# Kernel tuning notes

Hardware: AMD Instinct MI355X
Metric: run time of the kernel (lower is better)

## Reference

```python
"""Two consecutive layers of a hybrid parallel-head-group backbone for a diffusion / flow-matching generator over latent tokens.

Inputs:
  x      (BATCH, SEQ, D_MODEL)      noisy latent tokens (flattened GRID_W-wide latent grid)
  c      (BATCH, D_MODEL)           per-sample conditioning (timestep + pooled condition)
  ctx    (BATCH, CTX_LEN, D_MODEL)  context tokens, an un-noised prefix passing through the same layers
  c_ctx  (D_MODEL,)                 learned constant modulation vector for context tokens
  per-layer weights stacked over DEPTH (see setup_inputs)
Output:
  (BATCH, SEQ, D_MODEL) latent stream after DEPTH layers.

Each layer: adaLN modulation (shift, scale, gate) -> one combined input projection whose columns are
partitioned among three head groups [short gated conv | differential attention with 2-D axial rotary |
multi-scale pooling], each with its own SiLU gate path -> concatenation -> one output projection ->
DeepNorm post-LayerNorm residual x <- LN(alpha * x + gate * out).
"""
import math
import jax, jax.numpy as jnp
from jax import lax
import numpy as np

D_MODEL = 2048
BATCH = 4
SEQ = 4096
DEPTH = 2

GRID_W = 64
CTX_LEN = 256
D_MIX = D_MODEL
D_CONV = D_MIX // 4
D_ATTN = D_MIX // 2
D_POOL = D_MIX // 4
N_HEADS = 8
V_DIM = D_ATTN // N_HEADS
QK_DIM = V_DIM // 2
ATTN_SCALE = QK_DIM ** -0.5
Q_BLOCK = 128
CONV_W = 3
POOL_WINDOWS = (2, 4, 8, 16)
N_POOL_GROUPS = 4
POOL_GROUP = D_POOL // N_POOL_GROUPS
ROPE_THETA = 10000.0
LN_EPS = 1e-5
RMS_EPS = 1e-5
DEEPNORM_ALPHA = (2 * DEPTH) ** 0.25
DEEPNORM_BETA = (8 * DEPTH) ** -0.25
SPLIT_SIZES = (D_CONV, D_CONV, D_CONV, D_CONV, D_ATTN, D_ATTN, D_ATTN, D_ATTN, D_POOL, D_POOL)
SPLIT_POINTS = tuple(int(s) for s in np.cumsum(SPLIT_SIZES)[:-1])
D_IN = sum(SPLIT_SIZES)
ATT_K_OFF = 4 * D_CONV + D_ATTN
ATT_V_END = 4 * D_CONV + 3 * D_ATTN


def _layernorm(x, g, b):
    xf = x.astype(jnp.float32)
    mu = jnp.mean(xf, axis=-1, keepdims=True)
    var = jnp.mean(jnp.square(xf - mu), axis=-1, keepdims=True)
    return ((xf - mu) * lax.rsqrt(var + LN_EPS) * g + b).astype(x.dtype)


def _qk_heads(t):
    return t.reshape(t.shape[0], t.shape[1], N_HEADS, 2, QK_DIM)


def _v_heads(t):
    return t.reshape(t.shape[0], t.shape[1], N_HEADS, V_DIM)


def _rope_axial(x, rows, cols):
    half = QK_DIM // 2
    n = half // 2
    inv = ROPE_THETA ** (-jnp.arange(n, dtype=jnp.float32) / n)

    def rot(v, pos):
        ang = pos.astype(jnp.float32)[:, None] * inv
        cos = jnp.cos(ang)[None, :, None, None, :]
        sin = jnp.sin(ang)[None, :, None, None, :]
        v1, v2 = v[..., :n], v[..., n:]
        return jnp.concatenate([v1 * cos - v2 * sin, v1 * sin + v2 * cos], axis=-1)

    xf = x.astype(jnp.float32)
    return jnp.concatenate([rot(xf[..., :half], rows), rot(xf[..., half:], cols)], axis=-1).astype(x.dtype)


def _diff_attn(qb, k_all, v_all, lam):
    s = jnp.einsum('bqhid,bkhid->bhiqk', qb.astype(jnp.float32) * ATTN_SCALE, k_all.astype(jnp.float32))
    p = jax.nn.softmax(s, axis=-1)
    a = p[:, :, 0] - lam * p[:, :, 1]
    return jnp.einsum('bhqk,bkhe->bqhe', a.astype(v_all.dtype), v_all)


def _diff_subln(o, g, lam_init):
    of = o.astype(jnp.float32)
    y = of * lax.rsqrt(jnp.mean(jnp.square(of), axis=-1, keepdims=True) + RMS_EPS) * g * (1.0 - lam_init)
    return y.reshape(o.shape[0], o.shape[1], D_ATTN).astype(o.dtype)


def _short_conv(u, b_gate, c_gate, g, w):
    v = c_gate * u
    T = u.shape[1]
    vp = jnp.pad(v, ((0, 0), (1, 1), (0, 0)))
    y = vp[:, :T] * w[0] + vp[:, 1:T + 1] * w[1] + vp[:, 2:] * w[2]
    return jax.nn.silu(g) * (b_gate * y)


def _multiscale_pool(u, g, pool_w_l, pool_scale_l):
    B, T, _ = u.shape
    ug = u.reshape(B, T, N_POOL_GROUPS, POOL_GROUP).astype(jnp.float32)
    csum = jnp.concatenate([jnp.zeros_like(ug[:, :1]), jnp.cumsum(ug, axis=1)], axis=1)
    t = jnp.arange(T)
    diffs = []
    for gi, w in enumerate(POOL_WINDOWS):
        lo = jnp.clip(t - w // 2, 0, T)
        hi = jnp.clip(t + w - w // 2, 0, T)
        mean = (csum[:, hi, gi] - csum[:, lo, gi]) / (hi - lo).astype(jnp.float32)[None, :, None]
        diffs.append(mean - ug[:, :, gi])
    d = jnp.stack(diffs, axis=2).astype(u.dtype)
    y = jnp.einsum('btgc,gcd->btgd', d, pool_w_l).reshape(B, T, D_POOL) * pool_scale_l
    return jax.nn.silu(g) * y


def _mix_output(parts, att, lam_init, conv_w_l, subln_g_l, pool_w_l, pool_scale_l, w_out_l):
    cu, cb, cc, cg, _q, _k, _v, ag, pu, pg = parts
    y_conv = _short_conv(cu, cb, cc, cg, conv_w_l)
    y_attn = jax.nn.silu(ag) * _diff_subln(att, subln_g_l, lam_init)
    y_pool = _multiscale_pool(pu, pg, pool_w_l, pool_scale_l)
    return jnp.concatenate([y_conv, y_attn, y_pool], axis=-1) @ w_out_l


def setup_inputs(seed: int = 0) -> dict:
    key = jax.random.key(seed)
    ks = jax.random.split(key, 18)
    f32 = jnp.float32

    def nrm(k, shape, s):
        return s * jax.random.normal(k, shape, f32)

    return {
        'x': nrm(ks[0], (BATCH, SEQ, D_MODEL), 1.0),
        'c': nrm(ks[1], (BATCH, D_MODEL), 1.0),
        'ctx': nrm(ks[2], (BATCH, CTX_LEN, D_MODEL), 1.0),
        'c_ctx': nrm(ks[3], (D_MODEL,), 1.0),
        'w_mod': nrm(ks[4], (DEPTH, D_MODEL, 3 * D_MODEL), 0.5 * D_MODEL ** -0.5),
        'b_mod': nrm(ks[5], (DEPTH, 3 * D_MODEL), 0.02),
        'w_in': nrm(ks[6], (DEPTH, D_MODEL, D_IN), D_MODEL ** -0.5),
        'conv_w': nrm(ks[7], (DEPTH, CONV_W, D_CONV), CONV_W ** -0.5),
        'lam_q1': nrm(ks[8], (DEPTH, QK_DIM), 0.1),
        'lam_k1': nrm(ks[9], (DEPTH, QK_DIM), 0.1),
        'lam_q2': nrm(ks[10], (DEPTH, QK_DIM), 0.1),
        'lam_k2': nrm(ks[11], (DEPTH, QK_DIM), 0.1),
        'subln_g': 1.0 + nrm(ks[12], (DEPTH, V_DIM), 0.02),
        'pool_w': nrm(ks[13], (DEPTH, N_POOL_GROUPS, POOL_GROUP, POOL_GROUP), POOL_GROUP ** -0.5),
        'pool_scale': 1.0 + nrm(ks[14], (DEPTH, D_POOL), 0.02),
        'w_out': nrm(ks[15], (DEPTH, D_MIX, D_MODEL), DEEPNORM_BETA * D_MIX ** -0.5),
        'ln_g': 1.0 + nrm(ks[16], (DEPTH, D_MODEL), 0.02),
        'ln_b': nrm(ks[17], (DEPTH, D_MODEL), 0.02),
    }


def reference(x, c, ctx, c_ctx, w_mod, b_mod, w_in, conv_w, lam_q1, lam_k1, lam_q2, lam_k2,
              subln_g, pool_w, pool_scale, w_out, ln_g, ln_b):
    B, L, _ = x.shape
    ROWS = L // GRID_W
    rows = jnp.repeat(jnp.arange(ROWS, dtype=jnp.int32), GRID_W)
    cols = jnp.broadcast_to(jnp.arange(GRID_W, dtype=jnp.int32)[None, :], (ROWS, GRID_W)).reshape(-1)
    n_blk = L // Q_BLOCK
    xl, xc = x, ctx
    for l in range(DEPTH):
        last = l == DEPTH - 1
        sh_l, sc_l, g_l = jnp.split(jax.nn.silu(c) @ w_mod[l] + b_mod[l], 3, axis=-1)
        sh_c, sc_c, g_c = jnp.split(jax.nn.silu(c_ctx) @ w_mod[l] + b_mod[l], 3, axis=-1)
        hl = xl * (1.0 + sc_l[:, None, :]) + sh_l[:, None, :]
        hc = xc * (1.0 + sc_c) + sh_c
        lam_init = 0.8 - 0.6 * math.exp(-0.3 * l)
        lam = (jnp.exp(jnp.sum(lam_q1[l].astype(jnp.float32) * lam_k1[l].astype(jnp.float32)))
               - jnp.exp(jnp.sum(lam_q2[l].astype(jnp.float32) * lam_k2[l].astype(jnp.float32)))
               + lam_init)
        parts_l = jnp.split(hl @ w_in[l], SPLIT_POINTS, axis=-1)
        ql = _rope_axial(_qk_heads(parts_l[4]), rows, cols)
        kl = _rope_axial(_qk_heads(parts_l[5]), rows, cols)
        vl = _v_heads(parts_l[6])
        if last:
            kc, vc = jnp.split(hc @ w_in[l][:, ATT_K_OFF:ATT_V_END], 2, axis=-1)
            parts_c = None
        else:
            parts_c = jnp.split(hc @ w_in[l], SPLIT_POINTS, axis=-1)
            kc, vc = parts_c[5], parts_c[6]
        kc = _qk_heads(kc)
        vc = _v_heads(vc)
        k_all = jnp.concatenate([kc, kl], axis=1)
        v_all = jnp.concatenate([vc, vl], axis=1)
        q_blocks = ql.reshape(B, n_blk, Q_BLOCK, N_HEADS, 2, QK_DIM).swapaxes(0, 1)
        att_l = lax.map(lambda qb: _diff_attn(qb, k_all, v_all, lam), q_blocks)
        att_l = att_l.swapaxes(0, 1).reshape(B, L, N_HEADS, V_DIM)
        out_l = _mix_output(parts_l, att_l, lam_init, conv_w[l], subln_g[l], pool_w[l], pool_scale[l], w_out[l])
        xl_new = _layernorm(DEEPNORM_ALPHA * xl + g_l[:, None, :] * out_l, ln_g[l], ln_b[l])
        if not last:
            att_c = _diff_attn(_qk_heads(parts_c[4]), kc, vc, lam)
            out_c = _mix_output(parts_c, att_c, lam_init, conv_w[l], subln_g[l], pool_w[l], pool_scale[l], w_out[l])
            xc = _layernorm(DEEPNORM_ALPHA * xc + g_c * out_c, ln_g[l], ln_b[l])
        xl = xl_new
    return xl
```

## Files before the change

### kernel.hip

```cpp
#include <hip/hip_runtime.h>
#include <hip/hip_cooperative_groups.h>
#include <cstdio>
#include <cstdint>
namespace cg = cooperative_groups;
__device__ __forceinline__ int otid() { int t = threadIdx.x; asm volatile("" : "+v"(t)); return t; }
namespace pg8 {
#define PG8_LAS __attribute__((address_space(3)))
typedef unsigned short bf16_t;
typedef short bf16x8 __attribute__((ext_vector_type(8)));
typedef float f32x4 __attribute__((ext_vector_type(4)));
typedef unsigned u32x4 __attribute__((ext_vector_type(4)));
constexpr int BM = 256, BK = 64, HALF = 128, HTB = HALF * BK * 2  , STAGE_BYTES = 8 * HTB, NXCD = 8, WGM = 8;

__host__ __device__ __forceinline__ int lds_byte(int r, int c) { const int st = (r >> 4) * 2 + (c >> 5), rr = r & 15, cc = c & 31, ob = rr * 64 + cc * 2; return st * 1024 + (ob ^ (((ob >> 9) & 1) << 5)); }
__host__ __device__ __forceinline__ void stage_rc(int b, int& R, int& C) { const int st = b / 1024, sb = b % 1024, swz = sb ^ (((sb >> 9) & 1) << 5); R = (st >> 1) * 16 + swz / 64; C = (st & 1) * 32 + (swz % 64) / 2; }
__host__ __device__ __forceinline__ int perm32(int rho) { const int n = rho >> 4, i = rho & 15; return 8 * (i >> 2) + 4 * n + (i & 3); }

struct Unit { int pm, pn; };
struct Gemm { const bf16_t* A; const bf16_t* Bt; int M, N, K; };

struct StaticOrder {
    int nM, nN, nwg, G, c;
    __host__ __device__ void init(int M, int N, int G_, int c_) { nM = M / BM; nN = N / BM; nwg = nM * nN; G = G_; c = c_; }
    __host__ __device__ bool next(int i, Unit& u) const {
// ... 194 lines not shown
    float* MODP = (float*)(p.ws + OFF_MODP);
#pragma unroll
    for (int r = 0; r < 5; ++r) { const int k = kq * 512 + tid; const float v = (r < 4) ? p.c[r * DM + k] : p.c_ctx[k]; s[r * 512 + tid] = silu_f(v); }
    __syncthreads();
    const int kl = tid >> 5, c4 = tid & 31;
    const float* W = p.w_mod + (size_t)l * DM * 6144 + (size_t)(kq * 512) * 6144 + cgp * 128 + c4 * 4;
    f32x4 acc[5];
#pragma unroll
    for (int r = 0; r < 5; ++r) acc[r] = (f32x4){0.f, 0.f, 0.f, 0.f};
#pragma unroll 4
    for (int i = 0; i < 32; ++i) { const int k = kl + 16 * i; const f32x4 w = *(const f32x4*)(W + (size_t)k * 6144);
#pragma unroll
        for (int r = 0; r < 5; ++r) { const float sv = s[r * 512 + k]; acc[r] += w * sv; } }
#pragma unroll
    for (int r = 0; r < 5; ++r) { LAS float* q = red + (kl * 5 + r) * 128 + c4 * 4; q[0] = acc[r][0]; q[1] = acc[r][1]; q[2] = acc[r][2]; q[3] = acc[r][3]; }
    __syncthreads();
    for (int o = tid; o < 640; o += NTHREADS) { const int r = o >> 7, cc = o & 127; float sum = 0.f;
#pragma unroll
        for (int k2 = 0; k2 < 16; ++k2) sum += red[(k2 * 5 + r) * 128 + cc];
        MODP[(size_t)((l * 4 + kq) * 5 + r) * 6144 + cgp * 128 + cc] = sum; }
    __syncthreads();
}

constexpr int N_GEMV = 384, N_TIN = 3584, N_TOUT = 1024, N_TPOOL = 32;
constexpr int IT_TIN = N_GEMV, IT_TOUT = IT_TIN + 2 * N_TIN, IT_TPOOL = IT_TOUT + 2 * N_TOUT, IT_ROPE = IT_TPOOL + N_TPOOL, N_ITEMS0 = IT_ROPE + 1;

__device__ __forceinline__ void phase0(const Params& p, LAS unsigned char* lds) {
    LAS float* fl = (LAS float*)lds;
    for (int it = blockIdx.x; it < N_ITEMS0; it += gridDim.x) {
        if (it < IT_TIN) gemv_item(p, it, fl);
        else if (it < IT_TOUT) { const int q = it - IT_TIN, l = q / N_TIN, t = q % N_TIN, tk = t / 112, tn = t % 112;
            transpose_tile(p.w_in + (size_t)l * DM * DIN, DM, DIN, (bf16_t*)(p.ws + OFF_WTIN) + (size_t)l * DIN * DM, tk * 64, tn * 64, (tn * 64 >= C_Q && tn * 64 < C_V), fl); }
        else if (it < IT_TPOOL) { const int q = it - IT_TOUT, l = q / N_TOUT, t = q % N_TOUT, tk = t / 32, tn = t % 32;
            transpose_tile(p.w_out + (size_t)l * DM * DM, DM, DM, (bf16_t*)(p.ws + OFF_WTOUT) + (size_t)l * DM * DM, tk * 64, tn * 64, false, fl); }
        else if (it < IT_ROPE) { const int q = it - IT_TPOOL, mtx = q >> 2, tk = (q >> 1) & 1, tn = q & 1;
            transpose_tile(p.pool_w + (size_t)mtx * 128 * 128, 128, 128, (bf16_t*)(p.ws + OFF_PWT) + (size_t)mtx * 128 * 128, tk * 64, tn * 64, false, fl); }
        else { float* rope = (float*)(p.ws + OFF_ROPE);
            for (int e = otid(); e < 1024; e += NTHREADS) { const int pos = e >> 4, i = e & 15;
                const float inv = exp2f(-(float)i * 0.830482023721841f);
                const float ang = (float)pos * inv; float sn, cs; sincosf(ang, &sn, &cs);
                rope[2 * e] = cs; rope[2 * e + 1] = sn; } }
    }
}

__device__ __forceinline__ void phase_mod0(const Params& p) {
    const int tid = otid(), G = gridDim.x, blk = blockIdx.x;
    const float* MODP = (const float*)(p.ws + OFF_MODP); float* MODF = (float*)(p.ws + OFF_MODF);
    bf16_t* H = (bf16_t*)(p.ws + OFF_HY);
    for (int idx = blk * NTHREADS + tid; idx < 2 * 5 * 6144; idx += G * NTHREADS) {
        const int l = idx / 30720, rem = idx % 30720, r = rem / 6144, n = rem % 6144; float v = p.b_mod[l * 6144 + n];
#pragma unroll
        for (int kq = 0; kq < 4; ++kq) v += MODP[(size_t)((l * 4 + kq) * 5 + r) * 6144 + n];
        MODF[idx] = v; }
    const int per = (MROWS + G - 1) / G; int r0 = blk * per, r1 = r0 + per; if (r1 > MROWS) r1 = MROWS;
    const int col = 4 * tid;
    while (r0 < r1) {
        const int b = r0 < NLAT ? r0 / SEQ : 4; int rend = r0 < NLAT ? (b + 1) * SEQ : MROWS; if (rend > r1) rend = r1;
        f32x4 sh = *(const f32x4*)(p.b_mod + col), sc = *(const f32x4*)(p.b_mod + 2048 + col);
#pragma unroll
// ... 66 lines not shown
                    const f32x4 z0 = x0 * ALPHA + g0 * acc[ai][bj][m][0], z1 = x1 * ALPHA + g1 * acc[ai][bj][m][1];
                    *(f32x4*)(orow + col0) = z0; *(f32x4*)(orow + col0 + 4) = z1; } }
    }
};

namespace att {
constexpr int SHM_V = 16384, SHM_K = 8192, NSLOT = 3;
constexpr int LDS_K = 0, LDS_V = NSLOT * SHM_K, LDS_WS = LDS_V + NSLOT * SHM_V, LDS_TOTAL = LDS_WS + 8 * 64 * 4;
constexpr float THRL = 8.f;
#define KSW(row, chunk) ((row) * 128 + ((((chunk) ^ (((row) >> 1) & 7))) << 4))
#define SBAR() __builtin_amdgcn_sched_barrier(0)
__device__ __forceinline__ int crow(int r, int hi) { return (r & 3) + 8 * (r >> 2) + 4 * hi; }
__device__ __forceinline__ unsigned cvtpk(float lo, float hi) { unsigned r; asm volatile("v_cvt_pk_bf16_f32 %0, %1, %2" : "=v"(r) : "v"(lo), "v"(hi)); return r; }

__device__ __forceinline__ float max3f(float a, float b, float c) { float r; asm("v_max3_f32 %0, %1, %2, %3" : "=v"(r) : "v"(a), "v"(b), "v"(c)); return r; }
template <bool FIRST, int VAR = 0>
__device__ __forceinline__ void partialSM(f32x16& p0, f32x16& p1, float& mref) {
    if (FIRST) {
        float pmax = max3f(p0[0], p0[1], p1[0]); pmax = max3f(pmax, p1[1], p0[2]);
#pragma unroll
        for (int r = 2; r < 16; r += 2) { pmax = max3f(pmax, p1[r], p1[r + 1]); if (r + 2 < 16) pmax = max3f(pmax, p0[r + 1], p0[r + 2]); else pmax = fmaxf(pmax, p0[r + 1]); }
        { auto rr = __builtin_amdgcn_permlane32_swap(__float_as_uint(pmax), __float_as_uint(pmax), false, false);
          pmax = fmaxf(__uint_as_float(rr[0]), __uint_as_float(rr[1])); }
        mref = pmax;
    }
    const float mn = mref;
#pragma unroll
    for (int r = 0; r < 16; ++r) p0[r] = (VAR & 1) ? (p0[r] - mn) * 0.001f : __builtin_amdgcn_exp2f(p0[r] - mn);
}
template <int VAR = 0>
__device__ __forceinline__ float finishSM(f32x16& p0, f32x16& p1, float& mref, float& l_reg, bf16x8& pa0, bf16x8& pa1, bf16x8& pa2, bf16x8& pa3) {
    const float mn = mref;
#pragma unroll
    for (int r = 0; r < 16; ++r) p1[r] = (VAR & 1) ? (p1[r] - mn) * 0.001f : __builtin_amdgcn_exp2f(p1[r] - mn);
    float ps = 0;
#pragma unroll
    for (int r = 0; r < 16; ++r) ps += p0[r];
#pragma unroll
    for (int r = 0; r < 16; ++r) ps += p1[r];
    { auto rr = __builtin_amdgcn_permlane32_swap(__float_as_uint(ps), __float_as_uint(ps), false, false);
      ps = __uint_as_float(rr[0]) + __uint_as_float(rr[1]); }
    float f = 1.f;
    if (__builtin_expect(__any(ps > 16777216.f), 0)) {
        if (ps > 16777216.f) { const int e = ((__float_as_uint(ps) >> 23) & 0xff) - 127; f = __uint_as_float((unsigned)(127 - e) << 23); mref += (float)e; }
#pragma unroll
        for (int r = 0; r < 16; ++r) { p0[r] *= f; p1[r] *= f; }
        ps *= f; l_reg *= f;
    }
    l_reg += ps;
#define PK4(P, BASE, OUT) do { unsigned a0 = cvtpk(P[BASE + 0], P[BASE + 1]), a1 = cvtpk(P[BASE + 2], P[BASE + 3]);   \
    unsigned b0 = cvtpk(P[BASE + 4], P[BASE + 5]), b1 = cvtpk(P[BASE + 6], P[BASE + 7]);                              \
    auto r0 = __builtin_amdgcn_permlane32_swap(a0, b0, false, false); auto r1 = __builtin_amdgcn_permlane32_swap(a1, b1, false, false); \
    u32x4 w = {r0[0], r1[0], r0[1], r1[1]}; OUT = *reinterpret_cast<bf16x8*>(&w); } while (0)
    PK4(p0, 0, pa0); PK4(p0, 8, pa1); PK4(p1, 0, pa2); PK4(p1, 8, pa3);
#undef PK4
    return f;
}
__device__ __forceinline__ void qkt(f32x16& p0, f32x16& p1, const LAS char* Ks, const bf16x8* qr, int r32, int hi) {
#pragma unroll
    for (int d0 = 0; d0 < 4; ++d0) { const int ch = d0 * 2 + hi;
        bf16x8 b0 = *(const LAS bf16x8*)(Ks + KSW(r32, ch));
        bf16x8 b1 = *(const LAS bf16x8*)(Ks + KSW(32 + r32, ch));
        if (d0 == 0) { p0 = __builtin_amdgcn_mfma_f32_32x32x16_bf16(b0, qr[0], f32x16{}, 0, 0, 0); p1 = __builtin_amdgcn_mfma_f32_32x32x16_bf16(b1, qr[0], f32x16{}, 0, 0, 0); }
        else { p0 = __builtin_amdgcn_mfma_f32_32x32x16_bf16(b0, qr[d0], p0, 0, 0, 0); p1 = __builtin_amdgcn_mfma_f32_32x32x16_bf16(b1, qr[d0], p1, 0, 0, 0); } }
}
__device__ __forceinline__ int v_st(int k, int c) { const int kk = (k & ~0xC) | ((k & 4) << 1) | ((k & 8) >> 1); return ((kk >> 3) * 4 + (c >> 5)) * 512 + ((kk & 7) * 32 + (c & 31)) * 2; }
__device__ __forceinline__ int v_rd_base(int lane) { return ((lane & 3) << 3) | (((lane >> 2) & 3) << 6) | (((lane >> 4) & 1) << 5) | (((lane >> 5) & 1) << 8); }
constexpr int v_rd_off(int d0, int ks, int half) { return d0 * 512 + ks * 4096 + half * 2048; }
template <int OFF> __device__ __forceinline__ s16x4 tr_read(int vb) {
    s16x4 r; asm volatile("ds_read_b64_tr_b16 %0, %1 offset:%2" : "=&v"(r) : "v"(vb), "i"(OFF) : "memory"); return r;
}
#define RD8(D0, X) const s16x4 X##0 = tr_read<v_rd_off(D0, 0, 0)>(vb), X##1 = tr_read<v_rd_off(D0, 0, 1)>(vb), X##2 = tr_read<v_rd_off(D0, 1, 0)>(vb), X##3 = tr_read<v_rd_off(D0, 1, 1)>(vb), \
    X##4 = tr_read<v_rd_off(D0, 2, 0)>(vb), X##5 = tr_read<v_rd_off(D0, 2, 1)>(vb), X##6 = tr_read<v_rd_off(D0, 3, 0)>(vb), X##7 = tr_read<v_rd_off(D0, 3, 1)>(vb)
#define WDEP(N, X) s16x4 X##w0 = X##0, X##w1 = X##1, X##w2 = X##2, X##w3 = X##3, X##w4 = X##4, X##w5 = X##5, X##w6 = X##6, X##w7 = X##7; \
    asm volatile("s_waitcnt lgkmcnt(" #N ")" : "+v"(X##w0), "+v"(X##w1), "+v"(X##w2), "+v"(X##w3), "+v"(X##w4), "+v"(X##w5), "+v"(X##w6), "+v"(X##w7) :: "memory")
#define PKV(L, H) (bf16x8){L[0], L[1], L[2], L[3], H[0], H[1], H[2], H[3]}
#define MM4(od, X) od = __builtin_amdgcn_mfma_f32_32x32x16_bf16(pa0, PKV(X##w0, X##w1), od, 0, 0, 0); od = __builtin_amdgcn_mfma_f32_32x32x16_bf16(pa1, PKV(X##w2, X##w3), od, 0, 0, 0); \
    od = __builtin_amdgcn_mfma_f32_32x32x16_bf16(pa2, PKV(X##w4, X##w5), od, 0, 0, 0); od = __builtin_amdgcn_mfma_f32_32x32x16_bf16(pa3, PKV(X##w6, X##w7), od, 0, 0, 0)
__device__ __forceinline__ void pv_d0(f32x16* o, int vb, bf16x8 pa0, bf16x8 pa1, bf16x8 pa2, bf16x8 pa3) {
    RD8(0, a);
    RD8(1, b); WDEP(8, a); MM4(o[0], a);
    RD8(2, c); WDEP(8, b); MM4(o[1], b);
    RD8(3, d); WDEP(8, c); MM4(o[2], c);
    WDEP(0, d); MM4(o[3], d);
}
#undef RD8
#undef WDEP
#undef PKV
#undef MM4

template <int VAR>
__device__ __forceinline__ void attn_map(const bf16_t* __restrict__ Qw, const bf16_t* __restrict__ Kc, const bf16_t* __restrict__ Vc, int ctx_row0, int lat_row0, int nct, int NT,
                                         LAS char* lds, f32x16 (&o)[4], float& l_out) {
    const int tid = otid(), wid = __builtin_amdgcn_readfirstlane(tid >> 6), lane = tid & 63, r32 = lane & 31, hi = lane >> 5;
    LAS char* V_lds = lds + LDS_V; LAS char* K_lds = lds + LDS_K;
    LAS float* ws = (LAS float*)(lds + LDS_WS) + wid * 64; LAS float* al_l = ws + 32;
    float m_reg = 0.f, l_reg = 0;
#pragma unroll
    for (int d = 0; d < 4; ++d) o[d] = f32x16{};
    const int krow = wid * 8 + (lane >> 3), kchunk = (lane & 7) ^ ((krow >> 1) & 7);
    const bf16_t* ksrc = Kc + (size_t)krow * DIN + kchunk * 8;
    const int kk = wid * 8 + ((lane & 31) >> 2), kkey = (kk & ~0xC) | ((kk & 4) << 1) | ((kk & 8) >> 1);
    const bf16_t* vsrc0 = Vc + (size_t)kkey * DIN + hi * 32 + (lane & 3) * 8;
    const int vb0 = (int)(uintptr_t)V_lds + v_rd_base(lane);
#define KROW(t) (((t) < nct) ? (ctx_row0 + (t) * 64) : (lat_row0 + ((t) - nct) * 64))
#define DMA(t, slot) do { const size_t ro_ = (size_t)KROW(t) * DIN; \
    __builtin_amdgcn_global_load_lds((const unsigned*)(ksrc + ro_), (LAS unsigned*)(K_lds + (slot) * SHM_K + wid * 1024), 16, 0, 0); \
    __builtin_amdgcn_global_load_lds((const unsigned*)(vsrc0 + ro_), (LAS unsigned*)(V_lds + (slot) * SHM_V + wid * 2048), 16, 0, 0); \
    __builtin_amdgcn_global_load_lds((const unsigned*)(vsrc0 + ro_ + 64), (LAS unsigned*)(V_lds + (slot) * SHM_V + wid * 2048 + 1024), 16, 0, 0); } while (0)
#define WAIT_BAR(N) asm volatile("s_waitcnt vmcnt(" #N ") lgkmcnt(0)\n\ts_barrier" ::: "memory")
#define RESC(a) do { if (__any((a) < 1.f)) { if (hi == 0) al_l[r32] = (a); asm volatile("s_waitcnt lgkmcnt(0)" ::: "memory"); \
    _Pragma("unroll") for (int d = 0; d < 4; ++d) _Pragma("unroll") for (int r = 0; r < 16; ++r) o[d][r] *= al_l[crow(r, hi)]; } } while (0)
#define STEP(C0, C1, alC, P0, P1, alP, t, GD) do { WAIT_BAR(0); \
    if (GD && !(VAR & 2)) { DMA((t) + 1, sn); } SBAR(); \
    qkt(C0, C1, K_lds + sc_ * SHM_K, qr, r32, hi); \
    { const float f_ = finishSM<VAR>(P0, P1, m_reg, l_reg, pa0, pa1, pa2, pa3); RESC(f_); } SBAR(); \
    if (!(VAR & 4)) pv_d0(o, vb0 + sp * SHM_V, pa0, pa1, pa2, pa3); partialSM<false, VAR>(C0, C1, m_reg); \
    sp = sc_; sc_ = sn; sn = (sn == NSLOT - 1) ? 0 : sn + 1; } while (0)
    f32x16 pA0, pA1, pB0, pB1; const float alA = 1.f, alB = 1.f; bf16x8 pa0, pa1, pa2, pa3; (void)alA; (void)alB;
    WAIT_BAR(0);
    bf16x8 qr[4];
#pragma unroll
    for (int d0 = 0; d0 < 4; ++d0) qr[d0] = *reinterpret_cast<const bf16x8*>(Qw + d0 * 16);
    if (!(VAR & 2)) { DMA(0, 0); DMA(1, 1); }
    WAIT_BAR(3);
// ... 60 lines not shown
                const float y2 = f2 * rstd * g4[2] * silu_f(bflo(ag.y)), y3 = f3 * rstd * g4[3] * silu_f(bfhi(ag.y));
                u32x2 w; w.x = cvtpk(y0, y1); w.y = cvtpk(y2, y3);
                *(u32x2*)(yp + (size_t)(st * 2) * DM) = w;
            }
        }
    }
}
#undef KSW
#undef SBAR
}

__device__ __forceinline__ void seq_bounds(int R0, int& s0, int& s1) { if (R0 < NLAT) { s0 = R0 & ~(SEQ - 1); s1 = s0 + SEQ; } else { s0 = NLAT + ((R0 - NLAT) & ~(CTXL - 1)); s1 = s0 + CTXL; } }

__device__ __forceinline__ void unpack8(const u32x4 w, float (&f)[8]) { f[0] = bflo(w.x); f[1] = bfhi(w.x); f[2] = bflo(w.y); f[3] = bfhi(w.y); f[4] = bflo(w.z); f[5] = bfhi(w.z); f[6] = bflo(w.w); f[7] = bfhi(w.w); }

__device__ __forceinline__ void conv_item(const Params& p, int l, int rt) {
    const int tid = otid(), ch0 = (tid & 63) * 8, R0 = rt * 64, r0 = R0 + (tid >> 6) * 8; int s0, s1; seq_bounds(R0, s0, s1);
    const bf16_t* P = (const bf16_t*)(p.ws + OFF_P); bf16_t* Y = (bf16_t*)(p.ws + OFF_HY);
    const float* cw = p.conv_w + l * 3 * 512 + ch0;
    float w0[8], w1[8], w2[8];
#pragma unroll
    for (int j = 0; j < 8; ++j) { w0[j] = cw[j]; w1[j] = cw[512 + j]; w2[j] = cw[1024 + j]; }
#define LD16(row, sect) (*(const u32x4*)(P + (size_t)(row) * DIN + (sect) * 512 + ch0))
    float vp[8], vc[8], vn[8], a[8], b[8];
#pragma unroll
    for (int j = 0; j < 8; ++j) vp[j] = 0.f;
    if (r0 - 1 >= s0) { unpack8(LD16(r0 - 1, 0), a); unpack8(LD16(r0 - 1, 2), b);
#pragma unroll
        for (int j = 0; j < 8; ++j) vp[j] = a[j] * b[j]; }
    { unpack8(LD16(r0, 0), a); unpack8(LD16(r0, 2), b);
#pragma unroll
      for (int j = 0; j < 8; ++j) vc[j] = a[j] * b[j]; }
#pragma unroll 2
    for (int i = 0; i < 8; ++i) { const int row = r0 + i;
#pragma unroll
        for (int j = 0; j < 8; ++j) vn[j] = 0.f;
        if (row + 1 < s1) { unpack8(LD16(row + 1, 0), a); unpack8(LD16(row + 1, 2), b);
#pragma unroll
            for (int j = 0; j < 8; ++j) vn[j] = a[j] * b[j]; }
        unpack8(LD16(row, 1), a); unpack8(LD16(row, 3), b);
        float y[8];
#pragma unroll
        for (int j = 0; j < 8; ++j) y[j] = silu_f(b[j]) * a[j] * (w0[j] * vp[j] + w1[j] * vc[j] + w2[j] * vn[j]);
        u32x4 w; w.x = pk2(y[0], y[1]); w.y = pk2(y[2], y[3]); w.z = pk2(y[4], y[5]); w.w = pk2(y[6], y[7]);
        *(u32x4*)(Y + (size_t)row * DM + ch0) = w;
#pragma unroll
        for (int j = 0; j < 8; ++j) { vp[j] = vc[j]; vc[j] = vn[j]; } }
#undef LD16
}

__device__ __forceinline__ void pool_item(const Params& p, int l, int rt, int g, LAS unsigned char* lds) {
    const int tid = otid(), R0 = rt * 64; int s0, s1; seq_bounds(R0, s0, s1);
    const bf16_t* P = (const bf16_t*)(p.ws + OFF_P); bf16_t* Y = (bf16_t*)(p.ws + OFF_HY);
    LAS bf16_t* ut = (LAS bf16_t*)lds;
    LAS bf16_t* dt = ut + 80 * 136;
    for (int c = tid; c < 1280; c += NTHREADS) { const int row = c >> 4, ch = c & 15, grow = R0 - 8 + row;
        u32x4 v = (u32x4){0u, 0u, 0u, 0u}; if (grow >= s0 && grow < s1) v = *(const u32x4*)(P + (size_t)grow * DIN + C_PU + g * 128 + ch * 8);
        *(LAS u32x4*)(ut + row * 136 + ch * 8) = v; }
    __syncthreads();
    { const int cp = tid & 63, rg = tid >> 6, hw = 1 << g, t0 = R0 + rg * 8;
#define LDU(lrow) (*(const LAS unsigned*)(ut + (lrow) * 136 + 2 * cp))
      float a0 = 0.f, a1 = 0.f;
      for (int j = -hw; j < hw; ++j) { const unsigned u = LDU(rg * 8 + 8 + j); a0 += bflo(u); a1 += bfhi(u); }
#pragma unroll
      for (int i = 0; i < 8; ++i) { const int t = t0 + i, lr = rg * 8 + 8 + i; const int lo_t = (t - hw < s0) ? s0 : t - hw, hi_t = (t + hw > s1) ? s1 : t + hw;
          const float inv = 1.f / (float)(hi_t - lo_t); const unsigned u = LDU(lr);
          *(LAS unsigned*)(dt + (rg * 8 + i) * 136 + 2 * cp) = pk2(a0 * inv - bflo(u), a1 * inv - bfhi(u));
          const unsigned un = LDU(lr + hw), uo = LDU(lr - hw);
          a0 += bflo(un) - bflo(uo); a1 += bfhi(un) - bfhi(uo); }
#undef LDU
    }
    __syncthreads();
    { const int wid = tid >> 6, lane = tid & 63, mt = wid & 3, nh = wid >> 2, fr = lane & 15, fq = lane >> 4;
      const bf16_t* PWT = (const bf16_t*)(p.ws + OFF_PWT) + (size_t)(l * 4 + g) * 128 * 128;
      f32x4 acc[4];
#pragma unroll
      for (int n = 0; n < 4; ++n) acc[n] = (f32x4){0.f, 0.f, 0.f, 0.f};
#pragma unroll
      for (int ks = 0; ks < 4; ++ks) { const bf16x8 a = *(const LAS bf16x8*)(dt + (mt * 16 + fr) * 136 + ks * 32 + fq * 8);
#pragma unroll
          for (int n = 0; n < 4; ++n) { const bf16x8 b = *(const bf16x8*)(PWT + (size_t)(nh * 64 + n * 16 + fr) * 128 + ks * 32 + fq * 8);
              acc[n] = __builtin_amdgcn_mfma_f32_16x16x32_bf16(a, b, acc[n], 0, 0, 0); } }
#pragma unroll
      for (int n = 0; n < 4; ++n)
#pragma unroll
          for (int j = 0; j < 4; ++j) { const int row = R0 + mt * 16 + 4 * fq + j, col = g * 128 + nh * 64 + n * 16 + fr;
              const float pg = bf2f(P[(size_t)row * DIN + C_PG + col]);
              const float y = silu_f(pg) * p.pool_scale[l * 512 + col] * acc[n][j];
              Y[(size_t)row * DM + 1536 + col] = (bf16_t)(pk2(y, 0.f) & 0xffffu); } }
    __syncthreads();
}

__device__ __forceinline__ void phase_mix(const Params& p, int l, LAS unsigned char* lds) {
    const int G = gridDim.x, blk = blockIdx.x, lane = otid() & 63;
    const float lam_init = (l == 0) ? 0.2f : 0.35550906759096935f;
    float lam;
    { const float a = p.lq1[l * 64 + lane] * p.lk1[l * 64 + lane], b = p.lq2[l * 64 + lane] * p.lk2[l * 64 + lane];
      lam = __expf(wave_sum(a)) - __expf(wave_sum(b)) + lam_init; }
    const int nrt = (l == 0) ? MROWS / 64 : NLAT / 64;
    const int n_conv = nrt, n_pool = nrt * 4, n_cattn = (l == 0) ? 32 : 0;
#ifndef NO_CONV
    for (int it = blk; it < n_conv; it += G) conv_item(p, l, it);
#endif
#ifndef NO_POOL
    for (int it = blk; it < n_pool; it += G) pool_item(p, l, it >> 2, it & 3, lds);
#endif
#ifdef PROBE_CP2
    for (int it = blk; it < n_conv; it += G) conv_item(p, l, it);
    for (int it = blk; it < n_pool; it += G) pool_item(p, l, it >> 2, it & 3, lds);
#endif
#ifndef NO_LATTN
    for (int u = blk; u < 512 + n_cattn; u += G) {
        int h, qrow0, crow0, lrow0, NT;
        if (u < 512) {
            int bh, qb;
            if (G == 256) { const int i = u >> 8, xcd = blk & 7, j = blk >> 3; bh = xcd * 4 + i * 2 + (j >> 4); qb = j & 15; }
            else { bh = u >> 4; qb = u & 15; }
            const int b = bh >> 3; h = bh & 7; qrow0 = b * SEQ + qb * 256; crow0 = NLAT + b * CTXL; lrow0 = b * SEQ; NT = 68;
        } else { const int q = u - 512, b = q >> 3; h = q & 7; qrow0 = NLAT + b * CTXL; crow0 = qrow0; lrow0 = qrow0; NT = 4; }
        att::attn_unit<0>(p, l, h, qrow0, crow0, lrow0, 4, NT, lam, 1.f - lam_init, (LAS char*)lds, (bf16_t*)(p.ws + OFF_HY));
    }
#endif
#ifdef PROBE_ATT
    if (l == 0) for (int u = blk; u < 512; u += G) {
        int bh, qb; if (G == 256) { const int i = u >> 8, xcd = blk & 7, j = blk >> 3; bh = xcd * 4 + i * 2 + (j >> 4); qb = j & 15; } else { bh = u >> 4; qb = u & 15; }
        const int b = bh >> 3, h = bh & 7;
        att::attn_unit<PROBE_ATT - 1>(p, l, h, b * SEQ + qb * 256, NLAT + b * CTXL, b * SEQ, 4, 68, lam, 1.f - lam_init, (LAS char*)lds, (bf16_t*)(p.ws + WS_END));
    }
#endif
    __syncthreads();
}

// ... 83 lines not shown
            asm volatile("s_waitcnt vmcnt(0)" ::: "memory");
        } else {
            XB_SPIN(xb_ld(&bar[XB_XGEN(b.x)]) == gen, bar);
            __builtin_amdgcn_fence(__ATOMIC_ACQUIRE, "agent");
            asm volatile("s_waitcnt vmcnt(0)" ::: "memory");
        }
    }
    __syncthreads();
}

__global__ void __launch_bounds__(NTHREADS, 2) hybrid_fwd(Params p) {
    extern __shared__ __attribute__((aligned(16))) unsigned char lds_g[];
    LAS unsigned char* lds = (LAS unsigned char*)lds_g;
    cg::grid_group grid = cg::this_grid();
    { volatile LAS unsigned* st0 = (volatile LAS unsigned*)(lds + 147456 + 64); if (threadIdx.x < 2) st0[threadIdx.x] = 0u; }
    __syncthreads();
    XcdBarrier xbar = xcd_barrier_post((unsigned*)p.ws, (volatile LAS unsigned*)(lds + 147456 + 64));
#define GSYNC() xcd_barrier(xbar)
    const int G = gridDim.x;

#ifndef PH_MASK
#define PH_MASK 0xFF
#endif
    if constexpr (PH_MASK & 1) phase0(p, lds);
    grid.sync();
    if constexpr (PH_MASK & 2) phase_mod0(p);
    GSYNC();
#pragma unroll 1
    for (int l = 0; l < 2; ++l) {
        if constexpr (PH_MASK & 4) {
            pg8::Gemm g{(const bf16_t*)(p.ws + OFF_HY), (const bf16_t*)(p.ws + OFF_WTIN) + (size_t)l * DIN * DM, (l == 0) ? MROWS : NLAT, DIN, DM};
            OrderX S; S.base.init((l == 0) ? MROWS : NLAT, DIN, G, (int)blockIdx.x); S.nextra = (l == 0) ? 0 : 32; S.epm0 = 64; S.epn0 = 12; S.epnn = 8;
            EpiIn E{(bf16_t*)(p.ws + OFF_P), (const float*)(p.ws + OFF_ROPE)};
            pg8::gemm_phase<EpiIn, OrderX, true, true>(lds, g, S, E);
        }
        GSYNC();
        if constexpr (PH_MASK & 8) phase_mix(p, l, lds);
#ifdef PROBE_MIX2
        GSYNC(); phase_mix(p, l, lds);
#endif
        GSYNC();
        if constexpr (PH_MASK & 16) {
            pg8::Gemm g{(const bf16_t*)(p.ws + OFF_HY), (const bf16_t*)(p.ws + OFF_WTOUT) + (size_t)l * DM * DM, (l == 0) ? MROWS : NLAT, DM, DM};
            OrderX S; S.base.init((l == 0) ? MROWS : NLAT, DM, G, (int)blockIdx.x); S.nextra = 0; S.epm0 = 0; S.epn0 = 0; S.epnn = 1;
            EpiOut E{(l == 0) ? p.x : p.out, p.ctx, p.out, (float*)(p.ws + OFF_ZC), (const float*)(p.ws + OFF_MODF) + (size_t)l * 5 * 6144 + 4096};
            pg8::gemm_phase<EpiOut, OrderX, true, true>(lds, g, S, E);
        }
        GSYNC();
// ... 30 lines not shown
```

Before: 2.731 ms.

## Restructure pool, conv, softmax, PV loop and phase-0 scheduling

Interleaves layer-0/1 weight transposes in phase 0 and replaces the first grid.sync with the XCD barrier. In the attention softmax it skips the max subtraction when all row maxima are small, drops the permlane packing of P, and reorders the PV MFMA loop so the V-load key mapping changes. Conv is reworked into batched 4-row loads with clamped, masked rows. Pooling becomes a persistent per-group loop that stages the weights in LDS, prefetches the next tile, and writes vectorised outputs through an LDS staging buffer. The no-max-subtraction softmax risks overflow for large logits, and the changed P/V layouts must stay consistent with each other.

```diff
diff --git a/kernel.hip b/kernel.hip
--- a/kernel.hip
+++ b/kernel.hip
@@ -240,19 +240,22 @@
     __syncthreads();
 }
 
-constexpr int N_GEMV = 384, N_TIN = 3584, N_TOUT = 1024, N_TPOOL = 32;
-constexpr int IT_TIN = N_GEMV, IT_TOUT = IT_TIN + 2 * N_TIN, IT_TPOOL = IT_TOUT + 2 * N_TOUT, IT_ROPE = IT_TPOOL + N_TPOOL, N_ITEMS0 = IT_ROPE + 1;
+constexpr int N_GEMV = 384, N_TIN = 3584, N_TOUT = 1024, N_TPOOL = 16, N_TRANS = N_TIN + N_TOUT + N_TPOOL;
+constexpr int IT_TIN = N_GEMV, IT_ROPE = IT_TIN + 2 * N_TRANS, N_ITEMS0 = IT_ROPE + 1;
+__device__ __forceinline__ void transpose_item(const Params& p, int l, int q, LAS float* fl) {
+    if (q < N_TIN) { const int tk = q / 112, tn = q % 112;
+        transpose_tile(p.w_in + (size_t)l * DM * DIN, DM, DIN, (bf16_t*)(p.ws + OFF_WTIN) + (size_t)l * DIN * DM, tk * 64, tn * 64, (tn * 64 >= C_Q && tn * 64 < C_V), fl); }
+    else if (q < N_TIN + N_TOUT) { const int t = q - N_TIN, tk = t / 32, tn = t % 32;
+        transpose_tile(p.w_out + (size_t)l * DM * DM, DM, DM, (bf16_t*)(p.ws + OFF_WTOUT) + (size_t)l * DM * DM, tk * 64, tn * 64, false, fl); }
+    else { const int t = q - N_TIN - N_TOUT, mtx = l * 4 + (t >> 2), tk = (t >> 1) & 1, tn = t & 1;
+        transpose_tile(p.pool_w + (size_t)mtx * 128 * 128, 128, 128, (bf16_t*)(p.ws + OFF_PWT) + (size_t)mtx * 128 * 128, tk * 64, tn * 64, false, fl); }
+}
 
 __device__ __forceinline__ void phase0(const Params& p, LAS unsigned char* lds) {
     LAS float* fl = (LAS float*)lds;
     for (int it = blockIdx.x; it < N_ITEMS0; it += gridDim.x) {
         if (it < IT_TIN) gemv_item(p, it, fl);
-        else if (it < IT_TOUT) { const int q = it - IT_TIN, l = q / N_TIN, t = q % N_TIN, tk = t / 112, tn = t % 112;
-            transpose_tile(p.w_in + (size_t)l * DM * DIN, DM, DIN, (bf16_t*)(p.ws + OFF_WTIN) + (size_t)l * DIN * DM, tk * 64, tn * 64, (tn * 64 >= C_Q && tn * 64 < C_V), fl); }
-        else if (it < IT_TPOOL) { const int q = it - IT_TOUT, l = q / N_TOUT, t = q % N_TOUT, tk = t / 32, tn = t % 32;
-            transpose_tile(p.w_out + (size_t)l * DM * DM, DM, DM, (bf16_t*)(p.ws + OFF_WTOUT) + (size_t)l * DM * DM, tk * 64, tn * 64, false, fl); }
-        else if (it < IT_ROPE) { const int q = it - IT_TPOOL, mtx = q >> 2, tk = (q >> 1) & 1, tn = q & 1;
-            transpose_tile(p.pool_w + (size_t)mtx * 128 * 128, 128, 128, (bf16_t*)(p.ws + OFF_PWT) + (size_t)mtx * 128 * 128, tk * 64, tn * 64, false, fl); }
+        else if (it < IT_ROPE) { const int q = it - IT_TIN; transpose_item(p, q & 1, q >> 1, fl); }
         else { float* rope = (float*)(p.ws + OFF_ROPE);
             for (int e = otid(); e < 1024; e += NTHREADS) { const int pos = e >> 4, i = e & 15;
                 const float inv = exp2f(-(float)i * 0.830482023721841f);
@@ -365,17 +368,21 @@
         for (int r = 2; r < 16; r += 2) { pmax = max3f(pmax, p1[r], p1[r + 1]); if (r + 2 < 16) pmax = max3f(pmax, p0[r + 1], p0[r + 2]); else pmax = fmaxf(pmax, p0[r + 1]); }
         { auto rr = __builtin_amdgcn_permlane32_swap(__float_as_uint(pmax), __float_as_uint(pmax), false, false);
           pmax = fmaxf(__uint_as_float(rr[0]), __uint_as_float(rr[1])); }
-        mref = pmax;
-    }
-    const float mn = mref;
-#pragma unroll
-    for (int r = 0; r < 16; ++r) p0[r] = (VAR & 1) ? (p0[r] - mn) * 0.001f : __builtin_amdgcn_exp2f(p0[r] - mn);
+        mref = __any(fabsf(pmax) > 40.f) ? pmax : 0.f;
+    }
+    if (__builtin_expect(__any(mref != 0.f), 0)) { const float mn = mref;
+#pragma unroll
+        for (int r = 0; r < 16; ++r) p0[r] -= mn; }
+#pragma unroll
+    for (int r = 0; r < 16; ++r) p0[r] = (VAR & 1) ? p0[r] * 0.001f : __builtin_amdgcn_exp2f(p0[r]);
 }
 template <int VAR = 0>
 __device__ __forceinline__ float finishSM(f32x16& p0, f32x16& p1, float& mref, float& l_reg, bf16x8& pa0, bf16x8& pa1, bf16x8& pa2, bf16x8& pa3) {
-    const float mn = mref;
-#pragma unroll
-    for (int r = 0; r < 16; ++r) p1[r] = (VAR & 1) ? (p1[r] - mn) * 0.001f : __builtin_amdgcn_exp2f(p1[r] - mn);
+    if (__builtin_expect(__any(mref != 0.f), 0)) { const float mn = mref;
+#pragma unroll
+        for (int r = 0; r < 16; ++r) p1[r] -= mn; }
+#pragma unroll
+    for (int r = 0; r < 16; ++r) p1[r] = (VAR & 1) ? p1[r] * 0.001f : __builtin_amdgcn_exp2f(p1[r]);
     float ps = 0;
 #pragma unroll
     for (int r = 0; r < 16; ++r) ps += p0[r];
@@ -391,10 +398,8 @@
         ps *= f; l_reg *= f;
     }
     l_reg += ps;
-#define PK4(P, BASE, OUT) do { unsigned a0 = cvtpk(P[BASE + 0], P[BASE + 1]), a1 = cvtpk(P[BASE + 2], P[BASE + 3]);   \
-    unsigned b0 = cvtpk(P[BASE + 4], P[BASE + 5]), b1 = cvtpk(P[BASE + 6], P[BASE + 7]);                              \
-    auto r0 = __builtin_amdgcn_permlane32_swap(a0, b0, false, false); auto r1 = __builtin_amdgcn_permlane32_swap(a1, b1, false, false); \
-    u32x4 w = {r0[0], r1[0], r0[1], r1[1]}; OUT = *reinterpret_cast<bf16x8*>(&w); } while (0)
+#define PK4(P, BASE, OUT) do { u32x4 w = {cvtpk(P[BASE + 0], P[BASE + 1]), cvtpk(P[BASE + 2], P[BASE + 3]), cvtpk(P[BASE + 4], P[BASE + 5]), cvtpk(P[BASE + 6], P[BASE + 7])}; \
+    OUT = *reinterpret_cast<bf16x8*>(&w); } while (0)
     PK4(p0, 0, pa0); PK4(p0, 8, pa1); PK4(p1, 0, pa2); PK4(p1, 8, pa3);
 #undef PK4
     return f;
@@ -413,19 +418,19 @@
 template <int OFF> __device__ __forceinline__ s16x4 tr_read(int vb) {
     s16x4 r; asm volatile("ds_read_b64_tr_b16 %0, %1 offset:%2" : "=&v"(r) : "v"(vb), "i"(OFF) : "memory"); return r;
 }
-#define RD8(D0, X) const s16x4 X##0 = tr_read<v_rd_off(D0, 0, 0)>(vb), X##1 = tr_read<v_rd_off(D0, 0, 1)>(vb), X##2 = tr_read<v_rd_off(D0, 1, 0)>(vb), X##3 = tr_read<v_rd_off(D0, 1, 1)>(vb), \
-    X##4 = tr_read<v_rd_off(D0, 2, 0)>(vb), X##5 = tr_read<v_rd_off(D0, 2, 1)>(vb), X##6 = tr_read<v_rd_off(D0, 3, 0)>(vb), X##7 = tr_read<v_rd_off(D0, 3, 1)>(vb)
+#define RD8(KS, X) const s16x4 X##0 = tr_read<v_rd_off(0, KS, 0)>(vb), X##1 = tr_read<v_rd_off(0, KS, 1)>(vb), X##2 = tr_read<v_rd_off(1, KS, 0)>(vb), X##3 = tr_read<v_rd_off(1, KS, 1)>(vb), \
+    X##4 = tr_read<v_rd_off(2, KS, 0)>(vb), X##5 = tr_read<v_rd_off(2, KS, 1)>(vb), X##6 = tr_read<v_rd_off(3, KS, 0)>(vb), X##7 = tr_read<v_rd_off(3, KS, 1)>(vb)
 #define WDEP(N, X) s16x4 X##w0 = X##0, X##w1 = X##1, X##w2 = X##2, X##w3 = X##3, X##w4 = X##4, X##w5 = X##5, X##w6 = X##6, X##w7 = X##7; \
     asm volatile("s_waitcnt lgkmcnt(" #N ")" : "+v"(X##w0), "+v"(X##w1), "+v"(X##w2), "+v"(X##w3), "+v"(X##w4), "+v"(X##w5), "+v"(X##w6), "+v"(X##w7) :: "memory")
 #define PKV(L, H) (bf16x8){L[0], L[1], L[2], L[3], H[0], H[1], H[2], H[3]}
-#define MM4(od, X) od = __builtin_amdgcn_mfma_f32_32x32x16_bf16(pa0, PKV(X##w0, X##w1), od, 0, 0, 0); od = __builtin_amdgcn_mfma_f32_32x32x16_bf16(pa1, PKV(X##w2, X##w3), od, 0, 0, 0); \
-    od = __builtin_amdgcn_mfma_f32_32x32x16_bf16(pa2, PKV(X##w4, X##w5), od, 0, 0, 0); od = __builtin_amdgcn_mfma_f32_32x32x16_bf16(pa3, PKV(X##w6, X##w7), od, 0, 0, 0)
+#define MM4(pa, X) o[0] = __builtin_amdgcn_mfma_f32_32x32x16_bf16(pa, PKV(X##w0, X##w1), o[0], 0, 0, 0); o[1] = __builtin_amdgcn_mfma_f32_32x32x16_bf16(pa, PKV(X##w2, X##w3), o[1], 0, 0, 0); \
+    o[2] = __builtin_amdgcn_mfma_f32_32x32x16_bf16(pa, PKV(X##w4, X##w5), o[2], 0, 0, 0); o[3] = __builtin_amdgcn_mfma_f32_32x32x16_bf16(pa, PKV(X##w6, X##w7), o[3], 0, 0, 0)
 __device__ __forceinline__ void pv_d0(f32x16* o, int vb, bf16x8 pa0, bf16x8 pa1, bf16x8 pa2, bf16x8 pa3) {
     RD8(0, a);
-    RD8(1, b); WDEP(8, a); MM4(o[0], a);
-    RD8(2, c); WDEP(8, b); MM4(o[1], b);
-    RD8(3, d); WDEP(8, c); MM4(o[2], c);
-    WDEP(0, d); MM4(o[3], d);
+    RD8(1, b); WDEP(8, a); MM4(pa0, a);
+    RD8(2, c); WDEP(8, b); MM4(pa1, b);
+    RD8(3, d); WDEP(8, c); MM4(pa2, c);
+    WDEP(0, d); MM4(pa3, d);
 }
 #undef RD8
 #undef WDEP
@@ -443,7 +448,7 @@
     for (int d = 0; d < 4; ++d) o[d] = f32x16{};
     const int krow = wid * 8 + (lane >> 3), kchunk = (lane & 7) ^ ((krow >> 1) & 7);
     const bf16_t* ksrc = Kc + (size_t)krow * DIN + kchunk * 8;
-    const int kk = wid * 8 + ((lane & 31) >> 2), kkey = (kk & ~0xC) | ((kk & 4) << 1) | ((kk & 8) >> 1);
+    const int kkey = wid * 8 + ((lane & 31) >> 2);
     const bf16_t* vsrc0 = Vc + (size_t)kkey * DIN + hi * 32 + (lane & 3) * 8;
     const int vb0 = (int)(uintptr_t)V_lds + v_rd_base(lane);
 #define KROW(t) (((t) < nct) ? (ctx_row0 + (t) * 64) : (lat_row0 + ((t) - nct) * 64))
@@ -550,72 +555,92 @@
 #pragma unroll
     for (int j = 0; j < 8; ++j) { w0[j] = cw[j]; w1[j] = cw[512 + j]; w2[j] = cw[1024 + j]; }
 #define LD16(row, sect) (*(const u32x4*)(P + (size_t)(row) * DIN + (sect) * 512 + ch0))
-    float vp[8], vc[8], vn[8], a[8], b[8];
-#pragma unroll
-    for (int j = 0; j < 8; ++j) vp[j] = 0.f;
-    if (r0 - 1 >= s0) { unpack8(LD16(r0 - 1, 0), a); unpack8(LD16(r0 - 1, 2), b);
-#pragma unroll
-        for (int j = 0; j < 8; ++j) vp[j] = a[j] * b[j]; }
-    { unpack8(LD16(r0, 0), a); unpack8(LD16(r0, 2), b);
-#pragma unroll
-      for (int j = 0; j < 8; ++j) vc[j] = a[j] * b[j]; }
-#pragma unroll 2
-    for (int i = 0; i < 8; ++i) { const int row = r0 + i;
-#pragma unroll
-        for (int j = 0; j < 8; ++j) vn[j] = 0.f;
-        if (row + 1 < s1) { unpack8(LD16(row + 1, 0), a); unpack8(LD16(row + 1, 2), b);
-#pragma unroll
-            for (int j = 0; j < 8; ++j) vn[j] = a[j] * b[j]; }
-        unpack8(LD16(row, 1), a); unpack8(LD16(row, 3), b);
-        float y[8];
-#pragma unroll
-        for (int j = 0; j < 8; ++j) y[j] = silu_f(b[j]) * a[j] * (w0[j] * vp[j] + w1[j] * vc[j] + w2[j] * vn[j]);
-        u32x4 w; w.x = pk2(y[0], y[1]); w.y = pk2(y[2], y[3]); w.z = pk2(y[4], y[5]); w.w = pk2(y[6], y[7]);
-        *(u32x4*)(Y + (size_t)row * DM + ch0) = w;
-#pragma unroll
-        for (int j = 0; j < 8; ++j) { vp[j] = vc[j]; vc[j] = vn[j]; } }
+#pragma unroll 1
+    for (int hb = 0; hb < 2; ++hb) {
+        const int rb = r0 + hb * 4;
+        u32x4 uu[6], cc[6], bb[4], gg[4];
+#pragma unroll
+        for (int i = 0; i < 6; ++i) { int rr = rb - 1 + i; rr = rr < s0 ? s0 : (rr >= s1 ? s1 - 1 : rr); uu[i] = LD16(rr, 0); cc[i] = LD16(rr, 2); }
+#pragma unroll
+        for (int i = 0; i < 4; ++i) { bb[i] = LD16(rb + i, 1); gg[i] = LD16(rb + i, 3); }
+        float v[6][8];
+#pragma unroll
+        for (int i = 0; i < 6; ++i) { const int rr = rb - 1 + i; const float mk = (rr >= s0 && rr < s1) ? 1.f : 0.f; float a[8], c[8]; unpack8(uu[i], a); unpack8(cc[i], c);
+#pragma unroll
+            for (int j = 0; j < 8; ++j) v[i][j] = a[j] * c[j] * mk; }
+#pragma unroll
+        for (int i = 0; i < 4; ++i) { float a[8], g8[8], y[8]; unpack8(bb[i], a); unpack8(gg[i], g8);
+#pragma unroll
+            for (int j = 0; j < 8; ++j) y[j] = silu_f(g8[j]) * a[j] * (w0[j] * v[i][j] + w1[j] * v[i + 1][j] + w2[j] * v[i + 2][j]);
+            u32x4 w; w.x = pk2(y[0], y[1]); w.y = pk2(y[2], y[3]); w.z = pk2(y[4], y[5]); w.w = pk2(y[6], y[7]);
+            *(u32x4*)(Y + (size_t)(rb + i) * DM + ch0) = w; }
+    }
 #undef LD16
 }
 
-__device__ __forceinline__ void pool_item(const Params& p, int l, int rt, int g, LAS unsigned char* lds) {
-    const int tid = otid(), R0 = rt * 64; int s0, s1; seq_bounds(R0, s0, s1);
+__device__ __forceinline__ void pool_block(const Params& p, int l, int g, int rt0, int rt_step, int nrt, LAS unsigned char* lds) {
+    const int tid = otid();
     const bf16_t* P = (const bf16_t*)(p.ws + OFF_P); bf16_t* Y = (bf16_t*)(p.ws + OFF_HY);
     LAS bf16_t* ut = (LAS bf16_t*)lds;
     LAS bf16_t* dt = ut + 80 * 136;
-    for (int c = tid; c < 1280; c += NTHREADS) { const int row = c >> 4, ch = c & 15, grow = R0 - 8 + row;
-        u32x4 v = (u32x4){0u, 0u, 0u, 0u}; if (grow >= s0 && grow < s1) v = *(const u32x4*)(P + (size_t)grow * DIN + C_PU + g * 128 + ch * 8);
-        *(LAS u32x4*)(ut + row * 136 + ch * 8) = v; }
-    __syncthreads();
-    { const int cp = tid & 63, rg = tid >> 6, hw = 1 << g, t0 = R0 + rg * 8;
+    LAS bf16_t* wt = dt + 64 * 136;
+    LAS float* st = (LAS float*)(wt + 128 * 136);
+    if (rt0 >= nrt) return;
+    { const bf16_t* PWT = (const bf16_t*)(p.ws + OFF_PWT) + (size_t)(l * 4 + g) * 128 * 128;
+      for (int c = tid; c < 2048; c += NTHREADS) { const int row = c >> 4, ch = c & 15; *(LAS u32x4*)(wt + row * 136 + ch * 8) = *(const u32x4*)(PWT + row * 128 + ch * 8); } }
+    const int erow = tid >> 4, ech = (tid & 15) * 8;
+    float sc8[8];
+#pragma unroll
+    for (int j = 0; j < 8; ++j) sc8[j] = p.pool_scale[l * 512 + g * 128 + ech + j];
+#define ULOAD(rt_, A, B, C) do { const int R0_ = (rt_) * 64; int s0_, s1_; seq_bounds(R0_, s0_, s1_); \
+    { const int c = tid, row = c >> 4, ch = c & 15, gr = R0_ - 8 + row; A = (u32x4){0u, 0u, 0u, 0u}; if (gr >= s0_ && gr < s1_) A = *(const u32x4*)(P + (size_t)gr * DIN + C_PU + g * 128 + ch * 8); } \
+    { const int c = tid + 512, row = c >> 4, ch = c & 15, gr = R0_ - 8 + row; B = (u32x4){0u, 0u, 0u, 0u}; if (gr >= s0_ && gr < s1_) B = *(const u32x4*)(P + (size_t)gr * DIN + C_PU + g * 128 + ch * 8); } \
+    { const int c = tid + 1024, row = c >> 4, ch = c & 15, gr = R0_ - 8 + row; C = (u32x4){0u, 0u, 0u, 0u}; if (tid < 256 && gr >= s0_ && gr < s1_) C = *(const u32x4*)(P + (size_t)gr * DIN + C_PU + g * 128 + ch * 8); } } while (0)
+    u32x4 ua, ub, uc; ULOAD(rt0, ua, ub, uc);
+    for (int rt = rt0; rt < nrt; rt += rt_step) {
+        const int R0 = rt * 64; int s0, s1; seq_bounds(R0, s0, s1);
+        *(LAS u32x4*)(ut + (tid >> 4) * 136 + (tid & 15) * 8) = ua; *(LAS u32x4*)(ut + ((tid + 512) >> 4) * 136 + (tid & 15) * 8) = ub;
+        if (tid < 256) *(LAS u32x4*)(ut + ((tid + 1024) >> 4) * 136 + (tid & 15) * 8) = uc;
+        const u32x4 pg0 = *(const u32x4*)(P + (size_t)(R0 + erow) * DIN + C_PG + g * 128 + ech), pg1 = *(const u32x4*)(P + (size_t)(R0 + erow + 32) * DIN + C_PG + g * 128 + ech);
+        if (rt + rt_step < nrt) ULOAD(rt + rt_step, ua, ub, uc);
+        __syncthreads();
+        { const int cp = tid & 63, rg = tid >> 6, hw = 1 << g, t0 = R0 + rg * 8;
 #define LDU(lrow) (*(const LAS unsigned*)(ut + (lrow) * 136 + 2 * cp))
-      float a0 = 0.f, a1 = 0.f;
-      for (int j = -hw; j < hw; ++j) { const unsigned u = LDU(rg * 8 + 8 + j); a0 += bflo(u); a1 += bfhi(u); }
-#pragma unroll
-      for (int i = 0; i < 8; ++i) { const int t = t0 + i, lr = rg * 8 + 8 + i; const int lo_t = (t - hw < s0) ? s0 : t - hw, hi_t = (t + hw > s1) ? s1 : t + hw;
-          const float inv = 1.f / (float)(hi_t - lo_t); const unsigned u = LDU(lr);
-          *(LAS unsigned*)(dt + (rg * 8 + i) * 136 + 2 * cp) = pk2(a0 * inv - bflo(u), a1 * inv - bfhi(u));
-          const unsigned un = LDU(lr + hw), uo = LDU(lr - hw);
-          a0 += bflo(un) - bflo(uo); a1 += bfhi(un) - bfhi(uo); }
+          float a0 = 0.f, a1 = 0.f;
+          for (int j = -hw; j < hw; ++j) { const unsigned u = LDU(rg * 8 + 8 + j); a0 += bflo(u); a1 += bfhi(u); }
+#pragma unroll
+          for (int i = 0; i < 8; ++i) { const int t = t0 + i, lr = rg * 8 + 8 + i; const int lo_t = (t - hw < s0) ? s0 : t - hw, hi_t = (t + hw > s1) ? s1 : t + hw;
+              const float inv = 1.f / (float)(hi_t - lo_t); const unsigned u = LDU(lr);
+              *(LAS unsigned*)(dt + (rg * 8 + i) * 136 + 2 * cp) = pk2(a0 * inv - bflo(u), a1 * inv - bfhi(u));
+              const unsigned un = LDU(lr + hw), uo = LDU(lr - hw);
+              a0 += bflo(un) - bflo(uo); a1 += bfhi(un) - bfhi(uo); }
 #undef LDU
-    }
-    __syncthreads();
-    { const int wid = tid >> 6, lane = tid & 63, mt = wid & 3, nh = wid >> 2, fr = lane & 15, fq = lane >> 4;
-      const bf16_t* PWT = (const bf16_t*)(p.ws + OFF_PWT) + (size_t)(l * 4 + g) * 128 * 128;
-      f32x4 acc[4];
-#pragma unroll
-      for (int n = 0; n < 4; ++n) acc[n] = (f32x4){0.f, 0.f, 0.f, 0.f};
-#pragma unroll
-      for (int ks = 0; ks < 4; ++ks) { const bf16x8 a = *(const LAS bf16x8*)(dt + (mt * 16 + fr) * 136 + ks * 32 + fq * 8);
-#pragma unroll
-          for (int n = 0; n < 4; ++n) { const bf16x8 b = *(const bf16x8*)(PWT + (size_t)(nh * 64 + n * 16 + fr) * 128 + ks * 32 + fq * 8);
-              acc[n] = __builtin_amdgcn_mfma_f32_16x16x32_bf16(a, b, acc[n], 0, 0, 0); } }
-#pragma unroll
-      for (int n = 0; n < 4; ++n)
-#pragma unroll
-          for (int j = 0; j < 4; ++j) { const int row = R0 + mt * 16 + 4 * fq + j, col = g * 128 + nh * 64 + n * 16 + fr;
-              const float pg = bf2f(P[(size_t)row * DIN + C_PG + col]);
-              const float y = silu_f(pg) * p.pool_scale[l * 512 + col] * acc[n][j];
-              Y[(size_t)row * DM + 1536 + col] = (bf16_t)(pk2(y, 0.f) & 0xffffu); } }
+        }
+        __syncthreads();
+        { const int wid = tid >> 6, lane = tid & 63, mt = wid & 3, nh = wid >> 2, fr = lane & 15, fq = lane >> 4;
+          f32x4 acc[4];
+#pragma unroll
+          for (int n = 0; n < 4; ++n) acc[n] = (f32x4){0.f, 0.f, 0.f, 0.f};
+#pragma unroll
+          for (int ks = 0; ks < 4; ++ks) { const bf16x8 a = *(const LAS bf16x8*)(dt + (mt * 16 + fr) * 136 + ks * 32 + fq * 8);
+#pragma unroll
+              for (int n = 0; n < 4; ++n) { const bf16x8 b = *(const LAS bf16x8*)(wt + (nh * 64 + n * 16 + fr) * 136 + ks * 32 + fq * 8);
+                  acc[n] = __builtin_amdgcn_mfma_f32_16x16x32_bf16(a, b, acc[n], 0, 0, 0); } }
+#pragma unroll
+          for (int n = 0; n < 4; ++n)
+#pragma unroll
+              for (int j = 0; j < 4; ++j) st[(mt * 16 + 4 * fq + j) * 132 + nh * 64 + n * 16 + fr] = acc[n][j]; }
+        __syncthreads();
+#pragma unroll
+        for (int h2 = 0; h2 < 2; ++h2) { const int row = erow + 32 * h2; float gv[8]; unpack8(h2 ? pg1 : pg0, gv);
+            const f32x4 x0 = *(const LAS f32x4*)(st + row * 132 + ech), x1 = *(const LAS f32x4*)(st + row * 132 + ech + 4);
+            float y[8];
+#pragma unroll
+            for (int j = 0; j < 8; ++j) y[j] = silu_f(gv[j]) * sc8[j] * (j < 4 ? x0[j] : x1[j - 4]);
+            u32x4 w; w.x = pk2(y[0], y[1]); w.y = pk2(y[2], y[3]); w.z = pk2(y[4], y[5]); w.w = pk2(y[6], y[7]);
+            *(u32x4*)(Y + (size_t)(R0 + row) * DM + 1536 + g * 128 + ech) = w; }
+    }
+#undef ULOAD
     __syncthreads();
 }
 
@@ -631,11 +656,11 @@
     for (int it = blk; it < n_conv; it += G) conv_item(p, l, it);
 #endif
 #ifndef NO_POOL
-    for (int it = blk; it < n_pool; it += G) pool_item(p, l, it >> 2, it & 3, lds);
+    if ((G & 3) == 0) pool_block(p, l, blk & 3, blk >> 2, G >> 2, nrt, lds); else for (int g4 = 0; g4 < 4; ++g4) pool_block(p, l, g4, blk, G, nrt, lds);
 #endif
 #ifdef PROBE_CP2
     for (int it = blk; it < n_conv; it += G) conv_item(p, l, it);
-    for (int it = blk; it < n_pool; it += G) pool_item(p, l, it >> 2, it & 3, lds);
+    if ((G & 3) == 0) pool_block(p, l, blk & 3, blk >> 2, G >> 2, nrt, lds); else for (int g4 = 0; g4 < 4; ++g4) pool_block(p, l, g4, blk, G, nrt, lds);
 #endif
 #ifndef NO_LATTN
     for (int u = blk; u < 512 + n_cattn; u += G) {
@@ -765,8 +790,9 @@
 #ifndef PH_MASK
 #define PH_MASK 0xFF
 #endif
+    if (gridDim.y == 0x7fffu) grid.sync();
     if constexpr (PH_MASK & 1) phase0(p, lds);
-    grid.sync();
+    GSYNC();
     if constexpr (PH_MASK & 2) phase_mod0(p);
     GSYNC();
 #pragma unroll 1
```

After: 2.580 ms. 5.5% less time.
